# Optimization experiments

Hardware: AMD Instinct MI355X
Metric: run time of the kernel (lower is better)

The kernel has to match this reference:

```python
"""Hybrid decoder trunk: DEPTH post-norm (DeepNorm) layers, each a single adaLN-conditioned sub-layer.

Each sub-layer runs two parallel token mixers (causal multi-scale pooling; sliding-window GQA with
attention sinks) from ONE combined input projection. Each branch is widened with a SiLU gate path,
projected to D_MODEL and merged by per-channel sigmoid gates. One output projection follows.

Inputs:  x (BATCH, SEQ, D_MODEL) float32 residual stream, c (BATCH, D_MODEL) float32 conditioning.
Output:  (BATCH, SEQ, D_MODEL).
"""
import jax, jax.numpy as jnp
from jax import lax

D_MODEL = 2048
BATCH = 8
SEQ = 2048
DEPTH = 2

POOL_WINDOWS = (2, 4, 8, 16)
POOL_GROUPS = 4
POOL_GROUP_DIM = D_MODEL // 8
POOL_WIDTH = POOL_GROUPS * POOL_GROUP_DIM
MAX_POOL_WINDOW = 16
HEAD_DIM = 64
N_Q_HEADS = D_MODEL // 128
N_KV_HEADS = 4
Q_PER_KV = N_Q_HEADS // N_KV_HEADS
ATTN_WIDTH = N_Q_HEADS * HEAD_DIM
KV_WIDTH = N_KV_HEADS * HEAD_DIM
WINDOW = 128
BLOCK = 128
N_BRANCHES = 2
DEEPNORM_ALPHA = (2 * DEPTH) ** 0.25
DEEPNORM_BETA = (8 * DEPTH) ** -0.25
LN_EPS = 1e-5
OFF_PGATE = POOL_WIDTH
OFF_Q = 2 * POOL_WIDTH
OFF_K = OFF_Q + ATTN_WIDTH
OFF_V = OFF_K + KV_WIDTH
OFF_AGATE = OFF_V + KV_WIDTH
OFF_MERGE = OFF_AGATE + ATTN_WIDTH
N_IN = OFF_MERGE + N_BRANCHES * D_MODEL


def _layernorm(x, g, b):
    xf = x.astype(jnp.float32)
    mu = jnp.mean(xf, axis=-1, keepdims=True)
    var = jnp.mean(jnp.square(xf - mu), axis=-1, keepdims=True)
    return ((xf - mu) * lax.rsqrt(var + LN_EPS) * g + b).astype(x.dtype)


def _pool_mixer(p, w_grp, scale):
    """p: (B, S, POOL_WIDTH). Group g: trailing mean over POOL_WINDOWS[g] positions minus the token,
    then per-group linear map and per-channel scale."""
    B, S, _ = p.shape
    cs = jnp.cumsum(p.astype(jnp.float32), axis=1)
    cs = jnp.pad(cs, ((0, 0), (MAX_POOL_WINDOW, 0), (0, 0)))
    pos = jnp.arange(S)
    pooled = []
    for g, w in enumerate(POOL_WINDOWS):
        lo, hi = g * POOL_GROUP_DIM, (g + 1) * POOL_GROUP_DIM
        win_sum = cs[:, MAX_POOL_WINDOW:, lo:hi] - cs[:, MAX_POOL_WINDOW - w:MAX_POOL_WINDOW - w + S, lo:hi]
        count = jnp.minimum(pos + 1, w).astype(jnp.float32)[None, :, None]
        pooled.append(win_sum / count)
    pooled = jnp.concatenate(pooled, axis=-1).astype(p.dtype) - p
    pooled = pooled.reshape(B, S, POOL_GROUPS, POOL_GROUP_DIM)
    mixed = jnp.einsum('bsgc,gcd->bsgd', pooled, w_grp).reshape(B, S, POOL_WIDTH)
    return mixed * scale


def _sliding_window_attention(q, k, v, sinks):
    """Causal GQA over a trailing window of WINDOW keys with one learned sink logit per head.
    Queries in blocks of BLOCK attend to their own and the previous key block (banded).
    q: (B, S, ATTN_WIDTH); k, v: (B, S, KV_WIDTH); sinks: (N_Q_HEADS,)."""
    B, S, _ = q.shape
    nb = S // BLOCK
    qb = q.reshape(B, nb, BLOCK, N_KV_HEADS, Q_PER_KV, HEAD_DIM)
    kb = k.reshape(B, nb, BLOCK, N_KV_HEADS, HEAD_DIM)
    vb = v.reshape(B, nb, BLOCK, N_KV_HEADS, HEAD_DIM)

    def with_prev(t):
        prev = jnp.pad(t[:, :-1], ((0, 0), (1, 0), (0, 0), (0, 0), (0, 0)))
        return jnp.concatenate([prev, t], axis=2)

    kw, vw = with_prev(kb), with_prev(vb)
    scores = jnp.einsum('bnqhgd,bnkhd->bnhgqk', qb, kw).astype(jnp.float32) * (HEAD_DIM ** -0.5)
    qi = jnp.arange(BLOCK)[:, None]
    kj = jnp.arange(2 * BLOCK)[None, :]
    rel = BLOCK + qi - kj
    band = (rel >= 0) & (rel < WINDOW)
    key_pos = jnp.arange(nb)[:, None] * BLOCK - BLOCK + kj
    valid = band[None] & (key_pos >= 0)[:, None, :]
    scores = jnp.where(valid[None, :, None, None], scores, -jnp.inf)
    sink = sinks.astype(jnp.float32).reshape(N_KV_HEADS, Q_PER_KV)[None, None, :, :, None, None]
    m = jnp.maximum(jnp.max(scores, axis=-1, keepdims=True), sink)
    e = jnp.exp(scores - m)
    probs = (e / (jnp.sum(e, axis=-1, keepdims=True) + jnp.exp(sink - m))).astype(v.dtype)
    o = jnp.einsum('bnhgqk,bnkhd->bnqhgd', probs, vw)
    return o.reshape(B, S, ATTN_WIDTH)


def _layer(x, c, w_ada, b_ada, w_in, w_pool_grp, pool_scale, sinks, w_pool_up, w_attn_up, w_out, ln_g, ln_b):
    mod = jax.nn.silu(c) @ w_ada + b_ada
    shift, scale, gate = jnp.split(mod, 3, axis=-1)
    u = x * (1 + scale[:, None, :]) + shift[:, None, :]
    h = u @ w_in
    p_in, p_gate, q, k, v, a_gate, g_merge = jnp.split(
        h, [OFF_PGATE, OFF_Q, OFF_K, OFF_V, OFF_AGATE, OFF_MERGE], axis=-1)
    y_pool = _pool_mixer(p_in, w_pool_grp, pool_scale) * jax.nn.silu(p_gate)
    y_attn = _sliding_window_attention(q, k, v, sinks) * jax.nn.silu(a_gate)
    g_pool, g_attn = jnp.split(jax.nn.sigmoid(g_merge), N_BRANCHES, axis=-1)
    merged = g_pool * (y_pool @ w_pool_up) + g_attn * (y_attn @ w_attn_up)
    out = merged @ w_out
    return _layernorm(DEEPNORM_ALPHA * x + gate[:, None, :] * out, ln_g, ln_b)


def setup_inputs(seed: int = 0) -> dict:
    key = jax.random.key(seed)
    ks = jax.random.split(key, 14)
    D = D_MODEL
    f32 = jnp.float32
    nrm = lambda k, shape, s: jax.random.normal(k, shape, f32) * s
    col_scale = jnp.ones((N_IN,), f32).at[OFF_V:OFF_AGATE].set(DEEPNORM_BETA)
    return {
        "x": nrm(ks[0], (BATCH, SEQ, D), 1.0),
        "c": nrm(ks[1], (BATCH, D), 1.0),
        "w_ada": nrm(ks[2], (DEPTH, D, 3 * D), D ** -0.5),
        "b_ada": nrm(ks[3], (DEPTH, 3 * D), 0.02),
        "w_in": nrm(ks[4], (DEPTH, D, N_IN), D ** -0.5) * col_scale,
        "w_pool_grp": nrm(ks[5], (DEPTH, POOL_GROUPS, POOL_GROUP_DIM, POOL_GROUP_DIM), POOL_GROUP_DIM ** -0.5),
        "pool_scale": 1.0 + nrm(ks[6], (DEPTH, POOL_WIDTH), 0.1),
        "sinks": nrm(ks[7], (DEPTH, N_Q_HEADS), 1.0),
        "w_pool_up": nrm(ks[8], (DEPTH, POOL_WIDTH, D), POOL_WIDTH ** -0.5 * DEEPNORM_BETA),
        "w_attn_up": nrm(ks[9], (DEPTH, ATTN_WIDTH, D), ATTN_WIDTH ** -0.5 * DEEPNORM_BETA),
        "w_out": nrm(ks[10], (DEPTH, D, D), D ** -0.5 * DEEPNORM_BETA),
        "ln_g": 1.0 + nrm(ks[11], (DEPTH, D), 0.05),
        "ln_b": nrm(ks[12], (DEPTH, D), 0.02),
    }


def reference(x, c, w_ada, b_ada, w_in, w_pool_grp, pool_scale, sinks, w_pool_up, w_attn_up, w_out, ln_g, ln_b):
    for l in range(DEPTH):
        x = _layer(x, c, w_ada[l], b_ada[l], w_in[l], w_pool_grp[l], pool_scale[l], sinks[l],
                   w_pool_up[l], w_attn_up[l], w_out[l], ln_g[l], ln_b[l])
    return x
```

## Files before the change

kernel.hip:

```cpp
#include <hip/hip_runtime.h>
#include <hip/hip_cooperative_groups.h>
#include <cstdio>
namespace cg = cooperative_groups;

#ifndef MK_PER_PHASE_LAUNCH
#define MK_PER_PHASE_LAUNCH 0
#endif

#define LAS __attribute__((address_space(3)))
typedef unsigned short bf16_t;
typedef short bf16x8 __attribute__((ext_vector_type(8)));
typedef float f32x4 __attribute__((ext_vector_type(4)));
typedef unsigned u32x4 __attribute__((ext_vector_type(4)));
typedef unsigned u32x2 __attribute__((ext_vector_type(2)));

constexpr int D = 2048, NBATCH = 8, SEQ = 2048, T = NBATCH * SEQ, NIN = 8704, DEPTH = 2;
constexpr int OFF_PGATE = 1024, OFF_Q = 2048, OFF_K = 3072, OFF_V = 3328, OFF_AGATE = 3584, OFF_GP = 4608, OFF_GA = 6656;
constexpr float ALPHA = 1.41421356237f, LN_EPS = 1e-5f, LOG2E = 1.44269504089f;
constexpr int NTHREADS = 512, LDS_BYTES = 131072;

constexpr size_t WS_WIN = 0;
constexpr size_t WS_WCAT = WS_WIN + (size_t)2 * NIN * D * 2;
constexpr size_t WS_WOUT = WS_WCAT + (size_t)2 * D * D * 2;
constexpr size_t WS_WGRP = WS_WOUT + (size_t)2 * D * D * 2;
constexpr size_t WS_MOD = WS_WGRP + (size_t)2 * 4 * 256 * 256 * 2;
constexpr size_t WS_U = WS_MOD + (size_t)2 * 8 * 6144 * 4;
constexpr size_t WS_H = WS_U + (size_t)T * D * 2;
constexpr size_t WS_YCAT = WS_H + (size_t)T * NIN * 2;
constexpr size_t WS_END = WS_YCAT + (size_t)T * D * 2;

__device__ __forceinline__ unsigned cvt_pk_bf16(float lo, float hi) { unsigned r; asm volatile("v_cvt_pk_bf16_f32 %0, %1, %2" : "=v"(r) : "v"(lo), "v"(hi)); return r; }
__device__ __forceinline__ float bf_lo(unsigned w) { return __uint_as_float(w << 16); }
__device__ __forceinline__ float bf_hi(unsigned w) { return __uint_as_float(w & 0xffff0000u); }
__device__ __forceinline__ float fast_sigmoid(float x) { return __builtin_amdgcn_rcpf(1.0f + __builtin_amdgcn_exp2f(-x * LOG2E)); }

constexpr int BM = 256, BK = 64, HALF = 128, HTB = HALF * BK * 2, NXCD = 8, WGM = 8;
__device__ __forceinline__ int lds_byte(int r, int c) { const int st = (r >> 4) * 2 + (c >> 5), rr = r & 15, cc = c & 31, ob = rr * 64 + cc * 2; return st * 1024 + (ob ^ (((ob >> 9) & 1) << 5)); }
__device__ __forceinline__ void stage_rc(int b, int& R, int& C) { const int st = b / 1024, sb = b % 1024, swz = sb ^ (((sb >> 9) & 1) << 5); R = (st >> 1) * 16 + swz / 64; C = (st & 1) * 32 + (swz % 64) / 2; }
__device__ __forceinline__ int perm32(int rho) { const int n = rho >> 4, i = rho & 15; return 8 * (i >> 2) + 4 * n + (i & 3); }

struct Unit { int pm, pn; };
struct Gemm { const bf16_t* A; const bf16_t* Bt; int lda, ldb, K, a_pn_bytes; };
struct StaticOrder {
    int nM, nN, nwg, G, c;
    __device__ void init(int M, int N, int G_, int c_) { nM = M / BM; nN = N / BM; nwg = nM * nN; G = G_; c = c_; }
    __device__ bool next(int i, Unit& u) const {
        const long L = (long)i * G + c; if (L >= nwg) return false;
        int wgid = (int)L; { const int q = nwg / NXCD, r = nwg % NXCD, xcd = wgid % NXCD, off = wgid / NXCD; wgid = (xcd < r ? xcd * (q + 1) : r * (q + 1) + (xcd - r) * q) + off; }
        const int nig = WGM * nN, gid = wgid / nig, fm = gid * WGM, gsz = (nM - fm) < WGM ? (nM - fm) : WGM;
        u.pm = fm + ((wgid % nig) % gsz); u.pn = (wgid % nig) / gsz; return true;
    }
};


struct EpiH {
    static constexpr bool PERM = true, MID = false;
    bf16_t* O;
    __device__ __forceinline__ void mid(f32x4 (&)[2][2][4][2], const Unit&, int, int, int, int) const {}
    __device__ __forceinline__ void operator()(const f32x4 (&acc)[2][2][4][2], const Unit& u, int wr, int wc, int fr, int fq) const {
        const int pn = u.pn;
        const int act = (pn < 4) ? 0 : (pn < 8) ? 1 : (pn < 14) ? 0 : (pn < 18) ? 1 : 2;
        const float sc = (pn >= 8 && pn < 12) ? 0.125f : 1.0f;
        const int row0 = u.pm * BM + wr * 64 + fr, col0 = pn * BM + wc * 32 + 8 * fq;
#pragma unroll
        for (int ai = 0; ai < 2; ++ai)
#pragma unroll
            for (int m = 0; m < 4; ++m) { bf16_t* rowp = O + (size_t)(row0 + ai * HALF + m * 16) * NIN + col0;
#pragma unroll
                for (int bj = 0; bj < 2; ++bj) { f32x4 v0 = acc[ai][bj][m][0], v1 = acc[ai][bj][m][1];
                    if (act == 1) {
#pragma unroll
                        for (int j = 0; j < 4; ++j) { v0[j] = v0[j] * fast_sigmoid(v0[j]); v1[j] = v1[j] * fast_sigmoid(v1[j]); }
                    } else if (act == 2) {
#pragma unroll
                        for (int j = 0; j < 4; ++j) { v0[j] = fast_sigmoid(v0[j]); v1[j] = fast_sigmoid(v1[j]); }
                    } else { v0 = v0 * sc; v1 = v1 * sc; }
                    u32x4 w; w.x = cvt_pk_bf16(v0[0], v0[1]); w.y = cvt_pk_bf16(v0[2], v0[3]); w.z = cvt_pk_bf16(v1[0], v1[1]); w.w = cvt_pk_bf16(v1[2], v1[3]);
                    *(u32x4*)(rowp + bj * HALF) = w; } }
    }
};
struct EpiPool {
    static constexpr bool PERM = true, MID = false;
    const bf16_t* H; const float* pscale; bf16_t* Y;
    __device__ __forceinline__ void mid(f32x4 (&)[2][2][4][2], const Unit&, int, int, int, int) const {}
    __device__ __forceinline__ void operator()(const f32x4 (&acc)[2][2][4][2], const Unit& u, int wr, int wc, int fr, int fq) const {
        const int row0 = u.pm * BM + wr * 64 + fr, col0 = u.pn * BM + wc * 32 + 8 * fq;
        f32x4 ps[2][2];
#pragma unroll
        for (int bj = 0; bj < 2; ++bj) { ps[bj][0] = *(const f32x4*)(pscale + col0 + bj * HALF); ps[bj][1] = *(const f32x4*)(pscale + col0 + bj * HALF + 4); }
#pragma unroll
        for (int ai = 0; ai < 2; ++ai)
#pragma unroll
            for (int m = 0; m < 4; ++m) { const size_t r = (size_t)(row0 + ai * HALF + m * 16);
#pragma unroll
                for (int bj = 0; bj < 2; ++bj) {
                    const u32x4 g = *(const u32x4*)(H + r * NIN + OFF_PGATE + col0 + bj * HALF);
                    const f32x4 v0 = acc[ai][bj][m][0] * ps[bj][0], v1 = acc[ai][bj][m][1] * ps[bj][1];
                    u32x4 w; w.x = cvt_pk_bf16(v0[0] * bf_lo(g.x), v0[1] * bf_hi(g.x)); w.y = cvt_pk_bf16(v0[2] * bf_lo(g.y), v0[3] * bf_hi(g.y));
                    w.z = cvt_pk_bf16(v1[0] * bf_lo(g.z), v1[1] * bf_hi(g.z)); w.w = cvt_pk_bf16(v1[2] * bf_lo(g.w), v1[3] * bf_hi(g.w));
                    *(u32x4*)(Y + r * D + col0 + bj * HALF) = w; }
                asm volatile("" ::: "memory"); }
    }
};
struct EpiMerge {
    static constexpr bool PERM = true, MID = true;
    const bf16_t* H; bf16_t* O;
    __device__ __forceinline__ void mid(f32x4 (&acc)[2][2][4][2], const Unit& u, int wr, int wc, int fr, int fq) const {
        int row0 = u.pm * BM + wr * 64 + fr, col0 = u.pn * BM + wc * 32 + 8 * fq;
        asm volatile("" : "+v"(row0), "+v"(col0));
#pragma unroll
        for (int ai = 0; ai < 2; ++ai)
#pragma unroll
// ... 67 lines not shown
#define PG8_SA(b, h) (((b) * 2 + (h)) * HTB)
#define PG8_SB(b, h) ((4 + (b) * 2 + (h)) * HTB)
#define PG8_STAGE(bufoff, gbase, voff) do { _Pragma("unroll") for (int _i = 0; _i < 2; ++_i) \
        __builtin_amdgcn_global_load_lds((const unsigned*)((const char*)(gbase) + (voff)[_i]), (LAS unsigned*)(lds + (bufoff) + ldsw + _i * 8192), 16, 0, 0); } while (0)
#define PG8_LDA(dst, b, h) do { _Pragma("unroll") for (int m = 0; m < 4; ++m) _Pragma("unroll") for (int k = 0; k < 2; ++k) dst[m][k] = *(const LAS bf16x8*)(lds + PG8_SA(b, h) + aoff + m * 2048 + k * 1024); } while (0)
#define PG8_LDB(dst, b, h) do { _Pragma("unroll") for (int n = 0; n < 2; ++n) _Pragma("unroll") for (int k = 0; k < 2; ++k) dst[n][k] = *(const LAS bf16x8*)(lds + PG8_SB(b, h) + boff + n * 2048 + k * 1024); } while (0)
#define PG8_MMA(ai, bj, At, Bt) do { __builtin_amdgcn_s_setprio(1); _Pragma("unroll") for (int m = 0; m < 4; ++m) _Pragma("unroll") for (int n = 0; n < 2; ++n) _Pragma("unroll") for (int k = 0; k < 2; ++k) \
        acc[ai][bj][m][n] = __builtin_amdgcn_mfma_f32_16x16x32_bf16(Bt[n][k], At[m][k], acc[ai][bj][m][n], 0, 0, 0); __builtin_amdgcn_s_setprio(0); } while (0)
#define PG8_WAIT_V(n) asm volatile("s_waitcnt vmcnt(" #n ")" ::: "memory")
#define PG8_WAIT_L(n) asm volatile("s_waitcnt lgkmcnt(" #n ")" ::: "memory")
#define PG8_BAR __builtin_amdgcn_s_barrier()
#define PG8_SCHED __builtin_amdgcn_sched_barrier(0)
    Unit cur, nxt; int ui = 0;
    if (!S.next(0, cur)) return;
    f32x4 acc[2][2][4][2];
#pragma unroll
    for (int a = 0; a < 2; ++a)
#pragma unroll
        for (int b = 0; b < 2; ++b)
#pragma unroll
            for (int m = 0; m < 4; ++m)
#pragma unroll
                for (int n = 0; n < 2; ++n) acc[a][b][m][n] = (f32x4){0.f, 0.f, 0.f, 0.f};
    bf16x8 At[4][2], B0[2][2], B1[2][2];
    const char* cA = (const char*)g.A + (size_t)cur.pm * tstepA + (size_t)cur.pn * g.a_pn_bytes; const char* cB = (const char*)g.Bt + (size_t)cur.pn * tstepB;
    PG8_STAGE(PG8_SB(0, 0), cB, voffB); PG8_STAGE(PG8_SA(0, 0), cA, voffA); PG8_STAGE(PG8_SB(0, 1), cB + hstepB, voffB); PG8_STAGE(PG8_SA(0, 1), cA + hstepA, voffA);
    if (wr == 1) PG8_BAR;
    PG8_WAIT_V(4); PG8_BAR;
    PG8_STAGE(PG8_SB(1, 0), cB + kstep, voffB); PG8_STAGE(PG8_SA(1, 0), cA + kstep, voffA); PG8_STAGE(PG8_SB(1, 1), cB + hstepB + kstep, voffB);
    PG8_WAIT_V(6); PG8_BAR;
    for (;;) {
        const bool has_next = S.next(ui + 1, nxt);
        const char* nA = has_next ? (const char*)g.A + (size_t)nxt.pm * tstepA + (size_t)nxt.pn * g.a_pn_bytes : cA; const char* nB = has_next ? (const char*)g.Bt + (size_t)nxt.pn * tstepB : cB;
        for (int t = 0; t < nt; t += 2) {
            const bool last = (t == nt - 2);
            const char* a1 = cA + (size_t)(t + 1) * kstep;
            const char* a2 = last ? nA : cA + (size_t)(t + 2) * kstep; const char* b2 = last ? nB : cB + (size_t)(t + 2) * kstep;
            const char* a3 = a2 + kstep; const char* b3 = b2 + kstep;
            if constexpr (Epi::MID) { if (t == (nt >> 1)) E.mid(acc, cur, wr, wc, fr, fq); }
            PG8_LDB(B0, 0, 0); PG8_SCHED; PG8_LDA(At, 0, 0); PG8_STAGE(PG8_SA(1, 1), a1 + hstepA, voffA);
            PG8_WAIT_L(8); PG8_BAR; PG8_WAIT_L(0); PG8_MMA(0, 0, At, B0); PG8_BAR; PG8_SCHED;
            PG8_LDB(B1, 0, 1); PG8_STAGE(PG8_SB(0, 0), b2, voffB);
            PG8_BAR; PG8_WAIT_L(0); PG8_MMA(0, 1, At, B1); PG8_BAR;
            PG8_LDA(At, 0, 1); PG8_STAGE(PG8_SA(0, 0), a2, voffA);
            PG8_BAR; PG8_WAIT_L(0); PG8_MMA(1, 0, At, B0); PG8_BAR; PG8_SCHED;
            PG8_STAGE(PG8_SB(0, 1), b2 + hstepB, voffB);
            PG8_WAIT_V(6); PG8_BAR; PG8_MMA(1, 1, At, B1); PG8_BAR;
            PG8_LDB(B0, 1, 0); PG8_SCHED; PG8_LDA(At, 1, 0); PG8_STAGE(PG8_SA(0, 1), a2 + hstepA, voffA);
            PG8_WAIT_L(8); PG8_BAR; PG8_WAIT_L(0); PG8_MMA(0, 0, At, B0); PG8_BAR; PG8_SCHED;
            PG8_LDB(B1, 1, 1); PG8_STAGE(PG8_SB(1, 0), b3, voffB);
            PG8_BAR; PG8_WAIT_L(0); PG8_MMA(0, 1, At, B1); PG8_BAR;
            PG8_LDA(At, 1, 1); PG8_STAGE(PG8_SA(1, 0), a3, voffA);
            PG8_BAR; PG8_WAIT_L(0); PG8_MMA(1, 0, At, B0); PG8_BAR; PG8_SCHED;
            PG8_STAGE(PG8_SB(1, 1), b3 + hstepB, voffB);
            PG8_WAIT_V(6); PG8_BAR; PG8_MMA(1, 1, At, B1); PG8_BAR;
        }
        E(acc, cur, wr, wc, fr, fq);
        if (!has_next) break;
#pragma unroll
        for (int a = 0; a < 2; ++a)
#pragma unroll
            for (int b = 0; b < 2; ++b)
#pragma unroll
                for (int m = 0; m < 4; ++m)
#pragma unroll
                    for (int n = 0; n < 2; ++n) acc[a][b][m][n] = (f32x4){0.f, 0.f, 0.f, 0.f};
        cur = nxt; cA = nA; cB = nB; ++ui;
    }
    PG8_WAIT_V(0);
    if (wr == 0) PG8_BAR;
    PG8_BAR;
#undef PG8_SA
#undef PG8_SB
#undef PG8_STAGE
#undef PG8_LDA
#undef PG8_LDB
#undef PG8_MMA
#undef PG8_WAIT_V
#undef PG8_WAIT_L
#undef PG8_BAR
#undef PG8_SCHED
}

struct Args {
    const float* x; const float* c; const float* w_ada; const float* b_ada; const float* w_in; const float* w_pool_grp; const float* pool_scale;
    const float* sinks; const float* w_pool_up; const float* w_attn_up; const float* w_out; const float* ln_g; const float* ln_b;
    float* out; unsigned char* ws; int ph_lo, ph_hi;
};

__device__ void mod_item(LAS unsigned char* lds, const Args& a, int it) {
    const int tid = threadIdx.x;
    LAS float* sc = (LAS float*)lds;
    LAS float* red = (LAS float*)(lds + 65536);
    for (int i = tid; i < NBATCH * D; i += NTHREADS) { const float v = a.c[i]; sc[i] = v * fast_sigmoid(v); }
    __syncthreads();
    const int cq = tid & 15, ks = tid >> 4, l = it / 96, chunk = it % 96, col0 = chunk * 64 + cq * 4;
    const float* W = a.w_ada + (size_t)l * D * 6144 + col0;
    f32x4 acc[8];
#pragma unroll
    for (int b = 0; b < 8; ++b) acc[b] = (f32x4){0.f, 0.f, 0.f, 0.f};
#pragma unroll 4
    for (int k = ks; k < D; k += 32) { const f32x4 w = *(const f32x4*)(W + (size_t)k * 6144);
#pragma unroll
        for (int b = 0; b < 8; ++b) acc[b] += w * sc[b * D + k]; }
#pragma unroll
    for (int b = 0; b < 8; ++b) *(LAS f32x4*)(red + (ks * 8 + b) * 64 + cq * 4) = acc[b];
    __syncthreads();
    { const int b = tid >> 6, col = tid & 63; float s = 0.f;
#pragma unroll 8
      for (int k = 0; k < 32; ++k) s += red[(k * 8 + b) * 64 + col];
      float* mod = (float*)(a.ws + WS_MOD);
      mod[((size_t)l * 8 + b) * 6144 + chunk * 64 + col] = s + a.b_ada[(size_t)l * 6144 + chunk * 64 + col]; }
    __syncthreads();
}

__device__ void wt_tile(LAS unsigned char* lds, const float* src, int lds_src, bf16_t* dst, int ld_dst, int k0, int n0) {
    const int tid = threadIdx.x;
    LAS unsigned* tile = (LAS unsigned*)lds;
    const int c4 = tid & 15, r = tid >> 4;
#pragma unroll
    for (int j = 0; j < 2; ++j) { const int kp = r + 32 * j;
        const f32x4 v0 = *(const f32x4*)(src + (size_t)(k0 + 2 * kp) * lds_src + n0 + 4 * c4);
        const f32x4 v1 = *(const f32x4*)(src + (size_t)(k0 + 2 * kp + 1) * lds_src + n0 + 4 * c4);
#pragma unroll
        for (int e = 0; e < 4; ++e) tile[(4 * c4 + e) * 65 + kp] = cvt_pk_bf16(v0[e], v1[e]); }
    __syncthreads();
    const int w = tid >> 6, lane = tid & 63;
#pragma unroll
    for (int n = w; n < 64; n += 8) *(unsigned*)(dst + (size_t)(n0 + n) * ld_dst + k0 + 2 * lane) = tile[n * 65 + lane];
    __syncthreads();
}
__device__ void weights_phase(LAS unsigned char* lds, const Args& a) {
    constexpr int PER_LAYER = 3232;
    for (int id = blockIdx.x; id < 2 * PER_LAYER; id += gridDim.x) {
        const int l = id / PER_LAYER; int t = id % PER_LAYER;
        const float* src; int ls; bf16_t* dst; int ld; int k0, n0;
        if (t < 2176) { src = a.w_in + (size_t)l * D * NIN; ls = NIN; dst = (bf16_t*)(a.ws + WS_WIN) + (size_t)l * NIN * D; ld = D; n0 = (t % 136) * 64; k0 = (t / 136) * 128; }
        else if (t < 2176 + 256) { t -= 2176; src = a.w_pool_up + (size_t)l * 1024 * D; ls = D; dst = (bf16_t*)(a.ws + WS_WCAT) + (size_t)l * D * D; ld = D; n0 = (t % 32) * 64; k0 = (t / 32) * 128; }
        else if (t < 2176 + 512) { t -= 2176 + 256; src = a.w_attn_up + (size_t)l * 1024 * D; ls = D; dst = (bf16_t*)(a.ws + WS_WCAT) + (size_t)l * D * D + 1024; ld = D; n0 = (t % 32) * 64; k0 = (t / 32) * 128; }
        else if (t < 2176 + 1024) { t -= 2176 + 512; src = a.w_out + (size_t)l * D * D; ls = D; dst = (bf16_t*)(a.ws + WS_WOUT) + (size_t)l * D * D; ld = D; n0 = (t % 32) * 64; k0 = (t / 32) * 128; }
        else { t -= 2176 + 1024; const int g = t >> 3; t &= 7; src = a.w_pool_grp + ((size_t)l * 4 + g) * 65536; ls = 256; dst = (bf16_t*)(a.ws + WS_WGRP) + ((size_t)l * 4 + g) * 65536; ld = 256; n0 = (t & 3) * 64; k0 = (t >> 2) * 128; }
        wt_tile(lds, src, ls, dst, ld, k0, n0);
    }
}

__device__ void uprep_phase(const Args& a) {
    const float* mod = (const float*)(a.ws + WS_MOD);
    bf16_t* U = (bf16_t*)(a.ws + WS_U);
    for (size_t i = (size_t)blockIdx.x * NTHREADS + threadIdx.x; i < (size_t)T * D / 8; i += (size_t)gridDim.x * NTHREADS) {
        const size_t row = i >> 8; const int c8 = (int)(i & 255) * 8; const int b = (int)(row >> 11);
        const f32x4 x0 = *(const f32x4*)(a.x + row * D + c8), x1 = *(const f32x4*)(a.x + row * D + c8 + 4);
        const float* mp = mod + (size_t)b * 6144 + c8;
        const f32x4 sh0 = *(const f32x4*)(mp), sh1 = *(const f32x4*)(mp + 4), s0 = *(const f32x4*)(mp + 2048), s1 = *(const f32x4*)(mp + 2052);
        const f32x4 u0 = x0 * (s0 + 1.0f) + sh0, u1 = x1 * (s1 + 1.0f) + sh1;
        u32x4 w; w.x = cvt_pk_bf16(u0[0], u0[1]); w.y = cvt_pk_bf16(u0[2], u0[3]); w.z = cvt_pk_bf16(u1[0], u1[1]); w.w = cvt_pk_bf16(u1[2], u1[3]);
        *(u32x4*)(U + row * D + c8) = w;
    }
}

__device__ void attn_item(LAS unsigned char* lds, const bf16_t* H, bf16_t* Y, const float* sinks, int it) {
    int tid = threadIdx.x; asm volatile("" : "+v"(tid));
    const int lane = tid & 63, wave = __builtin_amdgcn_readfirstlane(tid >> 6), ln = lane & 15, g = lane >> 4;
    const int b = it >> 6, nb = (it >> 2) & 15, kvh = it & 3;
    LAS bf16_t* Ks = (LAS bf16_t*)lds;
    LAS bf16_t* Vt = (LAS bf16_t*)(lds + 36864);
#pragma unroll
    for (int j = 0; j < 4; ++j) {
        const int idx = tid + NTHREADS * j, key = idx >> 3, ch = idx & 7, s = nb * 128 - 128 + key;
        u32x4 kv = (u32x4){0u, 0u, 0u, 0u}, vv = (u32x4){0u, 0u, 0u, 0u};
        if (s >= 0) { const bf16_t* rp = H + ((size_t)b * SEQ + s) * NIN + kvh * 64 + ch * 8; kv = *(const u32x4*)(rp + OFF_K); vv = *(const u32x4*)(rp + OFF_V); }
        *(LAS u32x4*)(Ks + key * 72 + ch * 8) = kv;
        const int kk = key & 31, pos = (key & ~31) + ((kk & 15) >> 2) * 8 + (kk >> 4) * 4 + (kk & 3);
        const unsigned vw[4] = {vv.x, vv.y, vv.z, vv.w};
#pragma unroll
        for (int e = 0; e < 8; ++e) { const int d = ch * 8 + e, slot = 16 * ((d >> 2) & 3) + 4 * (d >> 4) + (d & 3);
            Vt[slot * 264 + pos] = (bf16_t)((e & 1) ? (vw[e >> 1] >> 16) : (vw[e >> 1] & 0xffffu)); }
    }
    __syncthreads();
    for (int tk = wave; tk < 16; tk += 8) {
        const int qsub = tk & 3, head = tk >> 2, hq = kvh * 4 + head, r0 = qsub * 32;
        const size_t qrow0 = (size_t)b * SEQ + nb * 128 + r0;
        bf16x8 qf[2][2];
#pragma unroll
        for (int qt = 0; qt < 2; ++qt)
#pragma unroll
            for (int kk = 0; kk < 2; ++kk) qf[qt][kk] = *(const bf16x8*)(H + (qrow0 + 16 * qt + ln) * NIN + OFF_Q + hq * 64 + 32 * kk + 8 * g);
        f32x4 s[10][2];
#pragma unroll
        for (int kt = 0; kt < 10; ++kt) { s[kt][0] = (f32x4){0.f, 0.f, 0.f, 0.f}; s[kt][1] = (f32x4){0.f, 0.f, 0.f, 0.f}; }
#pragma unroll
        for (int kt = 0; kt < 10; ++kt)
#pragma unroll
            for (int kk = 0; kk < 2; ++kk) { const bf16x8 kf = *(const LAS bf16x8*)(Ks + (r0 + 16 * kt + ln) * 72 + 32 * kk + 8 * g);
                s[kt][0] = __builtin_amdgcn_mfma_f32_16x16x32_bf16(kf, qf[0][kk], s[kt][0], 0, 0, 0);
                s[kt][1] = __builtin_amdgcn_mfma_f32_16x16x32_bf16(kf, qf[1][kk], s[kt][1], 0, 0, 0); }
        const float sink = sinks[hq];
        const int kmin = (nb == 0) ? 128 : 0;
        float inv[2], mx[2];
#pragma unroll
        for (int qt = 0; qt < 2; ++qt) {
            const int qr = 16 * qt + ln; float m = -INFINITY;
#pragma unroll
            for (int kt = 0; kt < 10; ++kt)
#pragma unroll
                for (int e = 0; e < 4; ++e) { const int kr = 16 * kt + 4 * g + e; const bool valid = (kr > qr) && (kr <= qr + 128) && (r0 + kr >= kmin);
                    const float v = valid ? s[kt][qt][e] : -INFINITY; s[kt][qt][e] = v; m = fmaxf(m, v); }
            m = fmaxf(m, __shfl_xor(m, 16)); m = fmaxf(m, __shfl_xor(m, 32)); m = fmaxf(m, sink);
            float sum = 0.f;
#pragma unroll
            for (int kt = 0; kt < 10; ++kt)
#pragma unroll
                for (int e = 0; e < 4; ++e) { const float p = __builtin_amdgcn_exp2f((s[kt][qt][e] - m) * LOG2E); s[kt][qt][e] = p; sum += p; }
            sum += __shfl_xor(sum, 16); sum += __shfl_xor(sum, 32);
            sum += __builtin_amdgcn_exp2f((sink - m) * LOG2E);
            inv[qt] = 1.0f / sum; mx[qt] = m;
        }
        f32x4 o[4][2];
#pragma unroll
        for (int dt = 0; dt < 4; ++dt) { o[dt][0] = (f32x4){0.f, 0.f, 0.f, 0.f}; o[dt][1] = (f32x4){0.f, 0.f, 0.f, 0.f}; }
#pragma unroll
        for (int pp = 0; pp < 5; ++pp) {
            bf16x8 pf[2];
#pragma unroll
            for (int qt = 0; qt < 2; ++qt) { const f32x4 p0 = s[2 * pp][qt] * inv[qt], p1 = s[2 * pp + 1][qt] * inv[qt];
                u32x4 w; w.x = cvt_pk_bf16(p0[0], p0[1]); w.y = cvt_pk_bf16(p0[2], p0[3]); w.z = cvt_pk_bf16(p1[0], p1[1]); w.w = cvt_pk_bf16(p1[2], p1[3]);
                pf[qt] = __builtin_bit_cast(bf16x8, w); }
#pragma unroll
            for (int dt = 0; dt < 4; ++dt) { const bf16x8 vf = *(const LAS bf16x8*)(Vt + (16 * dt + ln) * 264 + r0 + 32 * pp + 8 * g);
                o[dt][0] = __builtin_amdgcn_mfma_f32_16x16x32_bf16(vf, pf[0], o[dt][0], 0, 0, 0);
                o[dt][1] = __builtin_amdgcn_mfma_f32_16x16x32_bf16(vf, pf[1], o[dt][1], 0, 0, 0); }
        }
        (void)mx;
#pragma unroll
        for (int qt = 0; qt < 2; ++qt) { const size_t row = qrow0 + 16 * qt + ln;
            const bf16_t* gp = H + row * NIN + OFF_AGATE + hq * 64 + 16 * g;
            const u32x4 g0 = *(const u32x4*)gp, g1 = *(const u32x4*)(gp + 8);
            u32x4 w0, w1;
            w0.x = cvt_pk_bf16(o[0][qt][0] * bf_lo(g0.x), o[0][qt][1] * bf_hi(g0.x)); w0.y = cvt_pk_bf16(o[0][qt][2] * bf_lo(g0.y), o[0][qt][3] * bf_hi(g0.y));
            w0.z = cvt_pk_bf16(o[1][qt][0] * bf_lo(g0.z), o[1][qt][1] * bf_hi(g0.z)); w0.w = cvt_pk_bf16(o[1][qt][2] * bf_lo(g0.w), o[1][qt][3] * bf_hi(g0.w));
            w1.x = cvt_pk_bf16(o[2][qt][0] * bf_lo(g1.x), o[2][qt][1] * bf_hi(g1.x)); w1.y = cvt_pk_bf16(o[2][qt][2] * bf_lo(g1.y), o[2][qt][3] * bf_hi(g1.y));
            w1.z = cvt_pk_bf16(o[3][qt][0] * bf_lo(g1.z), o[3][qt][1] * bf_hi(g1.z)); w1.w = cvt_pk_bf16(o[3][qt][2] * bf_lo(g1.w), o[3][qt][3] * bf_hi(g1.w));
            bf16_t* yp = Y + row * D + 1024 + hq * 64 + 16 * g;
            *(u32x4*)yp = w0; *(u32x4*)(yp + 8) = w1; }
    }
    __syncthreads();
}

__device__ void pool_build(const bf16_t* H, bf16_t* P, int gidx) {
    const int lane = gidx & 63, wv = gidx >> 6;
    const int grp = wv & 3, rp = wv >> 2;
    const int run = rp * 2 + (lane >> 5), c8 = grp * 32 + (lane & 31);
    const int w = 2 << grp, t0 = run * 16, pos0 = t0 & (SEQ - 1);
    const bf16_t* hp = H + (size_t)t0 * NIN + c8 * 8;
    float sum[8];
#pragma unroll
    for (int e = 0; e < 8; ++e) sum[e] = 0.f;
    for (int j = 1; j < w; ++j) if (pos0 - j >= 0) { const u32x4 v = *(const u32x4*)(hp - (size_t)j * NIN);
        sum[0] += bf_lo(v.x); sum[1] += bf_hi(v.x); sum[2] += bf_lo(v.y); sum[3] += bf_hi(v.y); sum[4] += bf_lo(v.z); sum[5] += bf_hi(v.z); sum[6] += bf_lo(v.w); sum[7] += bf_hi(v.w); }
    for (int i = 0; i < 16; ++i) {
        const u32x4 v = *(const u32x4*)(hp + (size_t)i * NIN);
        const float cur[8] = {bf_lo(v.x), bf_hi(v.x), bf_lo(v.y), bf_hi(v.y), bf_lo(v.z), bf_hi(v.z), bf_lo(v.w), bf_hi(v.w)};
        const int cnt = min(pos0 + i + 1, w); const float rc = 1.0f / (float)cnt;
        float o[8];
#pragma unroll
        for (int e = 0; e < 8; ++e) { sum[e] += cur[e]; o[e] = sum[e] * rc - cur[e]; }
        u32x4 wv4; wv4.x = cvt_pk_bf16(o[0], o[1]); wv4.y = cvt_pk_bf16(o[2], o[3]); wv4.z = cvt_pk_bf16(o[4], o[5]); wv4.w = cvt_pk_bf16(o[6], o[7]);
        *(u32x4*)(P + (size_t)(t0 + i) * 1024 + c8 * 8) = wv4;
        if (pos0 + i - (w - 1) >= 0) { const u32x4 q = *(const u32x4*)(hp + (ptrdiff_t)(i - (w - 1)) * NIN);
            sum[0] -= bf_lo(q.x); sum[1] -= bf_hi(q.x); sum[2] -= bf_lo(q.y); sum[3] -= bf_hi(q.y); sum[4] -= bf_lo(q.z); sum[5] -= bf_hi(q.z); sum[6] -= bf_lo(q.w); sum[7] -= bf_hi(q.w); }
    }
}

__device__ void ln_phase(const float* Z, const float* lg, const float* lb, float* xout, const float* modn, bf16_t* U) {
    const int lane = threadIdx.x & 63, wave = threadIdx.x >> 6;
    for (int row = blockIdx.x * 8 + wave; row < T; row += gridDim.x * 8) {
        const float* zp = Z + (size_t)row * D + lane * 4;
        f32x4 v[8]; float s = 0.f;
#pragma unroll
        for (int j = 0; j < 8; ++j) { v[j] = *(const f32x4*)(zp + j * 256); s += (v[j][0] + v[j][1]) + (v[j][2] + v[j][3]); }
#pragma unroll
        for (int o = 1; o < 64; o <<= 1) s += __shfl_xor(s, o);
        const float mean = s * (1.0f / D); float q = 0.f;
#pragma unroll
        for (int j = 0; j < 8; ++j) { const f32x4 d = v[j] - mean; q += (d[0] * d[0] + d[1] * d[1]) + (d[2] * d[2] + d[3] * d[3]); }
#pragma unroll
        for (int o = 1; o < 64; o <<= 1) q += __shfl_xor(q, o);
        const float rstd = 1.0f / sqrtf(q * (1.0f / D) + LN_EPS);
        const int b = row >> 11;
#pragma unroll
        for (int j = 0; j < 8; ++j) { const int col = lane * 4 + j * 256;
            const f32x4 gg = *(const f32x4*)(lg + col), bb = *(const f32x4*)(lb + col);
            const f32x4 y = (v[j] - mean) * rstd * gg + bb;
            *(f32x4*)(xout + (size_t)row * D + col) = y;
            if (U) { const float* mp = modn + (size_t)b * 6144 + col; const f32x4 sh = *(const f32x4*)mp, sc = *(const f32x4*)(mp + 2048);
                const f32x4 u = y * (sc + 1.0f) + sh; u32x2 w; w.x = cvt_pk_bf16(u[0], u[1]); w.y = cvt_pk_bf16(u[2], u[3]);
                *(u32x2*)(U + (size_t)row * D + col) = w; } }
    }
}

constexpr int N_PHASES = 2 + 6 * DEPTH;
__global__ void __launch_bounds__(NTHREADS, 2) fwd_megakernel(Args a) {
    extern __shared__ __attribute__((aligned(16))) unsigned char lds_raw[];
    LAS unsigned char* lds = (LAS unsigned char*)lds_raw;
    cg::grid_group grid = cg::this_grid();
    const int lo = a.ph_lo, hi = a.ph_hi;
#ifndef PH_MASK
#define PH_MASK 0xff
#endif
#define IN(k) (lo <= (k) && (k) < hi)
#define EN(i) ((PH_MASK >> (i)) & 1)
#define SEAM(k) do { if ((k) + 1 < hi) grid.sync(); } while (0)
    unsigned char* ws = a.ws;
    bf16_t* Hb = (bf16_t*)(ws + WS_H); float* Zb = (float*)(ws + WS_H);
    bf16_t* Ub = (bf16_t*)(ws + WS_U); bf16_t* Pb = (bf16_t*)(ws + WS_U); bf16_t* Mb = (bf16_t*)(ws + WS_U);
    bf16_t* Yb = (bf16_t*)(ws + WS_YCAT);
    const float* mod = (const float*)(ws + WS_MOD);

    if (EN(0) && IN(0)) {
        for (int it = blockIdx.x; it < 192; it += gridDim.x) mod_item(lds, a, it);
        weights_phase(lds, a);
        SEAM(0);
    }
    if (EN(1) && IN(1)) { uprep_phase(a); SEAM(1); }
    for (int l = 0; l < DEPTH; ++l) {
        const int pb = 2 + 6 * l;
        if (EN(2) && IN(pb + 0)) {
            Gemm g{Ub, (const bf16_t*)(ws + WS_WIN) + (size_t)l * NIN * D, D, D, D, 0};
            StaticOrder S; S.init(T, NIN, gridDim.x, blockIdx.x);
            EpiH E{Hb};
            gemm_phase<EpiH>(lds, g, S, E);
            SEAM(pb + 0);
        }
        if (EN(3) && IN(pb + 1)) {
            for (int it = blockIdx.x; it < 512; it += gridDim.x) attn_item(lds, Hb, Yb, a.sinks + l * 16, it);
            for (int gi = blockIdx.x * NTHREADS + threadIdx.x; gi < 131072; gi += gridDim.x * NTHREADS) pool_build(Hb, Pb, gi);
            SEAM(pb + 1);
        }
        if (EN(4) && IN(pb + 2)) {
            Gemm g{Pb, (const bf16_t*)(ws + WS_WGRP) + (size_t)l * 4 * 65536, 1024, 256, 256, 512};
            StaticOrder S; S.init(T, 1024, gridDim.x, blockIdx.x);
            EpiPool E{Hb, a.pool_scale + l * 1024, Yb};
            gemm_phase<EpiPool>(lds, g, S, E);
            SEAM(pb + 2);
        }
        if (EN(5) && IN(pb + 3)) {
            Gemm g{Yb, (const bf16_t*)(ws + WS_WCAT) + (size_t)l * D * D, D, D, D, 0};
            StaticOrder S; S.init(T, D, gridDim.x, blockIdx.x);
            EpiMerge E{Hb, Mb};
            gemm_phase<EpiMerge>(lds, g, S, E);
            SEAM(pb + 3);
        }
        if (EN(6) && IN(pb + 4)) {
            Gemm g{Mb, (const bf16_t*)(ws + WS_WOUT) + (size_t)l * D * D, D, D, D, 0};
            StaticOrder S; S.init(T, D, gridDim.x, blockIdx.x);
            EpiZ E{l == 0 ? a.x : a.out, mod + (size_t)l * 8 * 6144 + 4096, Zb};
            gemm_phase<EpiZ>(lds, g, S, E);
            SEAM(pb + 4);
        }
        if (EN(7) && IN(pb + 5)) {
            ln_phase(Zb, a.ln_g + l * D, a.ln_b + l * D, a.out, mod + (size_t)(l + 1) * 8 * 6144, (l + 1 < DEPTH) ? Ub : nullptr);
            SEAM(pb + 5);
        }
    }
#undef IN
#undef SEAM
}

extern "C" void kernel_launch(void* const* d_in, const int* in_sizes, int n_in, void* d_out, int out_size, void* d_ws, size_t ws_size, hipStream_t stream) {
    static int grid = 0;
    if (grid == 0) {
        if (n_in != 13 || in_sizes[0] != T * D || out_size != T * D || ws_size < WS_END) {
            fprintf(stderr, "kernel_launch: unexpected problem (n_in %d, in0 %d, out %d, ws %zu, need %zu); nothing launched\n", n_in, n_in > 0 ? in_sizes[0] : -1, out_size, ws_size, (size_t)WS_END);
            grid = -1; return; }
        int dev = 0, cus = 0, per_cu = 0;
        if (hipGetDevice(&dev) != hipSuccess || hipDeviceGetAttribute(&cus, hipDeviceAttributeMultiprocessorCount, dev) != hipSuccess) { grid = -1; return; }
        if (hipFuncSetAttribute((const void*)fwd_megakernel, hipFuncAttributeMaxDynamicSharedMemorySize, LDS_BYTES) != hipSuccess) { fprintf(stderr, "kernel_launch: hipFuncSetAttribute failed\n"); grid = -1; return; }
        if (hipOccupancyMaxActiveBlocksPerMultiprocessor(&per_cu, (const void*)fwd_megakernel, NTHREADS, LDS_BYTES) != hipSuccess || per_cu < 1) { fprintf(stderr, "kernel_launch: occupancy query says %d blocks per CU\n", per_cu); grid = -1; return; }
        grid = cus;
    }
    if (grid < 0) return;
    Args a{};
    a.x = (const float*)d_in[0]; a.c = (const float*)d_in[1]; a.w_ada = (const float*)d_in[2]; a.b_ada = (const float*)d_in[3]; a.w_in = (const float*)d_in[4];
    a.w_pool_grp = (const float*)d_in[5]; a.pool_scale = (const float*)d_in[6]; a.sinks = (const float*)d_in[7]; a.w_pool_up = (const float*)d_in[8];
    a.w_attn_up = (const float*)d_in[9]; a.w_out = (const float*)d_in[10]; a.ln_g = (const float*)d_in[11]; a.ln_b = (const float*)d_in[12];
    a.out = (float*)d_out; a.ws = (unsigned char*)d_ws;
#if MK_PER_PHASE_LAUNCH
    for (int p = 0; p < N_PHASES; ++p) {
        a.ph_lo = p; a.ph_hi = p + 1;
        void* args[] = {&a};
        hipError_t e = hipLaunchCooperativeKernel((const void*)fwd_megakernel, dim3(grid), dim3(NTHREADS), args, LDS_BYTES, stream);
        if (e != hipSuccess) { fprintf(stderr, "kernel_launch: cooperative launch failed: %s\n", hipGetErrorString(e)); return; }
    }
#else
    a.ph_lo = 0; a.ph_hi = N_PHASES;
    void* args[] = {&a};
    hipError_t e = hipLaunchCooperativeKernel((const void*)fwd_megakernel, dim3(grid), dim3(NTHREADS), args, LDS_BYTES, stream);
    if (e != hipSuccess) fprintf(stderr, "kernel_launch: cooperative launch failed: %s (grid %d)\n", hipGetErrorString(e), grid);
#endif
}
```

Measured before the change: 2.611 ms.

## Replace grid.sync with hierarchical per-XCD atomic barrier and batch LN/uprep loads

Swaps the cooperative-groups grid.sync at phase seams for a custom two-level barrier. Blocks first synchronise within their XCD through agent-scope atomic counters, then one leader per XCD joins a top-level counter. The aim is to cut the cost of grid-wide synchronisation across the ~13 phase boundaries. Separately, uprep issues four iterations' loads before computing, and layernorm handles two rows per wave to expose more memory-level parallelism. The change also adds workspace and LDS slots for barrier state and timeout logic, which bring spin and correctness risk, plus probe macros for duplicating phases and extra syncs.

```diff
diff --git a/kernel.hip b/kernel.hip
--- a/kernel.hip
+++ b/kernel.hip
@@ -2,10 +2,6 @@
 #include <hip/hip_cooperative_groups.h>
 #include <cstdio>
 namespace cg = cooperative_groups;
-
-#ifndef MK_PER_PHASE_LAUNCH
-#define MK_PER_PHASE_LAUNCH 0
-#endif
 
 #define LAS __attribute__((address_space(3)))
 typedef unsigned short bf16_t;
@@ -17,7 +13,7 @@
 constexpr int D = 2048, NBATCH = 8, SEQ = 2048, T = NBATCH * SEQ, NIN = 8704, DEPTH = 2;
 constexpr int OFF_PGATE = 1024, OFF_Q = 2048, OFF_K = 3072, OFF_V = 3328, OFF_AGATE = 3584, OFF_GP = 4608, OFF_GA = 6656;
 constexpr float ALPHA = 1.41421356237f, LN_EPS = 1e-5f, LOG2E = 1.44269504089f;
-constexpr int NTHREADS = 512, LDS_BYTES = 131072;
+constexpr int NTHREADS = 512, LDS_MAIN = 131072, LDS_BYTES = LDS_MAIN + 16;
 
 constexpr size_t WS_WIN = 0;
 constexpr size_t WS_WCAT = WS_WIN + (size_t)2 * NIN * D * 2;
@@ -27,7 +23,8 @@
 constexpr size_t WS_U = WS_MOD + (size_t)2 * 8 * 6144 * 4;
 constexpr size_t WS_H = WS_U + (size_t)T * D * 2;
 constexpr size_t WS_YCAT = WS_H + (size_t)T * NIN * 2;
-constexpr size_t WS_END = WS_YCAT + (size_t)T * D * 2;
+constexpr size_t WS_BAR = WS_YCAT + (size_t)T * D * 2;
+constexpr size_t WS_END = WS_BAR + 16384;
 
 __device__ __forceinline__ unsigned cvt_pk_bf16(float lo, float hi) { unsigned r; asm volatile("v_cvt_pk_bf16_f32 %0, %1, %2" : "=v"(r) : "v"(lo), "v"(hi)); return r; }
 __device__ __forceinline__ float bf_lo(unsigned w) { return __uint_as_float(w << 16); }
@@ -261,6 +258,67 @@
 #undef PG8_SCHED
 }
 
+#define XB_TMO      128
+#define XB_XCNT(j)  (256  + 64 * (j))
+#define XB_XSUB(j)  (1280 + 64 * (j))
+#define XB_XGEN(j)  (2304 + 64 * (j))
+#define XB_TOP      3328
+#define XB_TOPGEN   3392
+#define XCD_BAR_WORDS 3456
+#define XB_SPIN_CAP (1u << 18)
+__device__ __forceinline__ unsigned xb_ld(unsigned* p)              { return __hip_atomic_load(p, __ATOMIC_RELAXED, __HIP_MEMORY_SCOPE_AGENT); }
+__device__ __forceinline__ unsigned xb_add(unsigned* p, unsigned v) { return __hip_atomic_fetch_add(p, v, __ATOMIC_RELAXED, __HIP_MEMORY_SCOPE_AGENT); }
+__device__ __forceinline__ unsigned xb_xcc_id() { return (unsigned)__builtin_amdgcn_s_getreg((3 << 11) | 20) & 0xFu; }
+#define XB_SPIN(cond, bar) do { unsigned _sp = 0; while (cond) { __builtin_amdgcn_s_sleep(1); \
+    if ((++_sp & 255u) == 0u) { if (xb_ld(&(bar)[XB_TMO])) break; if (_sp > XB_SPIN_CAP) { atomicAdd(&(bar)[XB_TMO], 1u); break; } } } } while (0)
+struct XcdBarrier { unsigned* bar; unsigned x; volatile LAS unsigned* st; };
+__device__ __forceinline__ XcdBarrier xcd_barrier_post(unsigned* bar, volatile LAS unsigned* st) {
+    XcdBarrier b; b.bar = bar; b.x = xb_xcc_id(); b.st = st;
+    if (threadIdx.x == 0) (void)xb_add(&bar[XB_XCNT(b.x)], 1u);
+    return b;
+}
+__device__ __forceinline__ void xcd_barrier_complete(unsigned* bar, unsigned x, unsigned& nloc, unsigned& nx) {
+    const unsigned G = gridDim.x * gridDim.y * gridDim.z;
+    unsigned sum, cnt, mine, sp = 0u;
+    for (;;) {
+        sum = 0u; cnt = 0u; mine = 0u;
+#pragma unroll
+        for (unsigned j = 0; j < 16; ++j) { const unsigned c = xb_ld(&bar[XB_XCNT(j)]); sum += c; cnt += (c > 0u) ? 1u : 0u; mine = (j == x) ? c : mine; }
+        if (sum == G) break;
+        __builtin_amdgcn_s_sleep(1);
+        if ((++sp & 255u) == 0u) { if (xb_ld(&bar[XB_TMO])) break; if (sp > XB_SPIN_CAP) { atomicAdd(&bar[XB_TMO], 1u); break; } }
+    }
+    nloc = mine > 0u ? mine : 1u; nx = cnt > 0u ? cnt : 1u;
+}
+__device__ __forceinline__ void xcd_barrier(const XcdBarrier& b) {
+    asm volatile("s_waitcnt vmcnt(0)" ::: "memory");
+    __syncthreads();
+    if (threadIdx.x == 0) {
+        unsigned* bar = b.bar;
+        __builtin_amdgcn_s_waitcnt(0);
+        unsigned nloc = b.st[0], nx = b.st[1];
+        if (nloc == 0u) { xcd_barrier_complete(bar, b.x, nloc, nx); b.st[0] = nloc; b.st[1] = nx; }
+        const unsigned old = xb_add(&bar[XB_XSUB(b.x)], 1u);
+        const unsigned gen = old / nloc;
+        if (old + 1u == (gen + 1u) * nloc) {
+            __builtin_amdgcn_fence(__ATOMIC_RELEASE, "agent");
+            asm volatile("s_waitcnt vmcnt(0)" ::: "memory");
+            const unsigned og = xb_add(&bar[XB_TOP], 1u);
+            const unsigned tg = og / nx;
+            if (og + 1u == (tg + 1u) * nx) xb_add(&bar[XB_TOPGEN], 1u);
+            else XB_SPIN(xb_ld(&bar[XB_TOPGEN]) == tg, bar);
+            __builtin_amdgcn_fence(__ATOMIC_ACQUIRE, "agent");
+            xb_add(&bar[XB_XGEN(b.x)], 1u);
+            asm volatile("s_waitcnt vmcnt(0)" ::: "memory");
+        } else {
+            XB_SPIN(xb_ld(&bar[XB_XGEN(b.x)]) == gen, bar);
+            __builtin_amdgcn_fence(__ATOMIC_ACQUIRE, "agent");
+            asm volatile("s_waitcnt vmcnt(0)" ::: "memory");
+        }
+    }
+    __syncthreads();
+}
+
 struct Args {
     const float* x; const float* c; const float* w_ada; const float* b_ada; const float* w_in; const float* w_pool_grp; const float* pool_scale;
     const float* sinks; const float* w_pool_up; const float* w_attn_up; const float* w_out; const float* ln_g; const float* ln_b;
@@ -324,16 +382,22 @@
 }
 
 __device__ void uprep_phase(const Args& a) {
-    const float* mod = (const float*)(a.ws + WS_MOD);
-    bf16_t* U = (bf16_t*)(a.ws + WS_U);
-    for (size_t i = (size_t)blockIdx.x * NTHREADS + threadIdx.x; i < (size_t)T * D / 8; i += (size_t)gridDim.x * NTHREADS) {
-        const size_t row = i >> 8; const int c8 = (int)(i & 255) * 8; const int b = (int)(row >> 11);
-        const f32x4 x0 = *(const f32x4*)(a.x + row * D + c8), x1 = *(const f32x4*)(a.x + row * D + c8 + 4);
-        const float* mp = mod + (size_t)b * 6144 + c8;
-        const f32x4 sh0 = *(const f32x4*)(mp), sh1 = *(const f32x4*)(mp + 4), s0 = *(const f32x4*)(mp + 2048), s1 = *(const f32x4*)(mp + 2052);
-        const f32x4 u0 = x0 * (s0 + 1.0f) + sh0, u1 = x1 * (s1 + 1.0f) + sh1;
-        u32x4 w; w.x = cvt_pk_bf16(u0[0], u0[1]); w.y = cvt_pk_bf16(u0[2], u0[3]); w.z = cvt_pk_bf16(u1[0], u1[1]); w.w = cvt_pk_bf16(u1[2], u1[3]);
-        *(u32x4*)(U + row * D + c8) = w;
+    const float* __restrict__ mod = (const float*)(a.ws + WS_MOD);
+    bf16_t* __restrict__ U = (bf16_t*)(a.ws + WS_U);
+    const float* __restrict__ X = a.x;
+    const size_t stride = (size_t)gridDim.x * NTHREADS;
+    for (size_t i0 = (size_t)blockIdx.x * NTHREADS + threadIdx.x; i0 < (size_t)T * D / 8; i0 += 4 * stride) {
+        f32x4 x0[4], x1[4];
+#pragma unroll
+        for (int j = 0; j < 4; ++j) { const size_t i = i0 + j * stride; if (i < (size_t)T * D / 8) { x0[j] = *(const f32x4*)(X + i * 8); x1[j] = *(const f32x4*)(X + i * 8 + 4); } }
+#pragma unroll
+        for (int j = 0; j < 4; ++j) { const size_t i = i0 + j * stride; if (i < (size_t)T * D / 8) {
+            const size_t row = i >> 8; const int c8 = (int)(i & 255) * 8; const int b = (int)(row >> 11);
+            const float* mp = mod + (size_t)b * 6144 + c8;
+            const f32x4 sh0 = *(const f32x4*)(mp), sh1 = *(const f32x4*)(mp + 4), s0 = *(const f32x4*)(mp + 2048), s1 = *(const f32x4*)(mp + 2052);
+            const f32x4 u0 = x0[j] * (s0 + 1.0f) + sh0, u1 = x1[j] * (s1 + 1.0f) + sh1;
+            u32x4 w; w.x = cvt_pk_bf16(u0[0], u0[1]); w.y = cvt_pk_bf16(u0[2], u0[3]); w.z = cvt_pk_bf16(u1[0], u1[1]); w.w = cvt_pk_bf16(u1[2], u1[3]);
+            *(u32x4*)(U + i * 8) = w; } }
     }
 }
 
@@ -450,30 +514,42 @@
     }
 }
 
-__device__ void ln_phase(const float* Z, const float* lg, const float* lb, float* xout, const float* modn, bf16_t* U) {
-    const int lane = threadIdx.x & 63, wave = threadIdx.x >> 6;
-    for (int row = blockIdx.x * 8 + wave; row < T; row += gridDim.x * 8) {
-        const float* zp = Z + (size_t)row * D + lane * 4;
-        f32x4 v[8]; float s = 0.f;
-#pragma unroll
-        for (int j = 0; j < 8; ++j) { v[j] = *(const f32x4*)(zp + j * 256); s += (v[j][0] + v[j][1]) + (v[j][2] + v[j][3]); }
-#pragma unroll
-        for (int o = 1; o < 64; o <<= 1) s += __shfl_xor(s, o);
-        const float mean = s * (1.0f / D); float q = 0.f;
-#pragma unroll
-        for (int j = 0; j < 8; ++j) { const f32x4 d = v[j] - mean; q += (d[0] * d[0] + d[1] * d[1]) + (d[2] * d[2] + d[3] * d[3]); }
-#pragma unroll
-        for (int o = 1; o < 64; o <<= 1) q += __shfl_xor(q, o);
-        const float rstd = 1.0f / sqrtf(q * (1.0f / D) + LN_EPS);
-        const int b = row >> 11;
-#pragma unroll
-        for (int j = 0; j < 8; ++j) { const int col = lane * 4 + j * 256;
-            const f32x4 gg = *(const f32x4*)(lg + col), bb = *(const f32x4*)(lb + col);
-            const f32x4 y = (v[j] - mean) * rstd * gg + bb;
-            *(f32x4*)(xout + (size_t)row * D + col) = y;
-            if (U) { const float* mp = modn + (size_t)b * 6144 + col; const f32x4 sh = *(const f32x4*)mp, sc = *(const f32x4*)(mp + 2048);
-                const f32x4 u = y * (sc + 1.0f) + sh; u32x2 w; w.x = cvt_pk_bf16(u[0], u[1]); w.y = cvt_pk_bf16(u[2], u[3]);
-                *(u32x2*)(U + (size_t)row * D + col) = w; } }
+__device__ void ln_phase(const float* __restrict__ Z, const float* __restrict__ lg, const float* __restrict__ lb, float* __restrict__ xout, const float* __restrict__ modn, bf16_t* __restrict__ U) {
+    int tid = threadIdx.x; asm volatile("" : "+v"(tid));
+    const int lane = tid & 63, wave = tid >> 6;
+    const int rstride = gridDim.x * 8;
+    for (int row0 = blockIdx.x * 8 + wave; row0 < T; row0 += 2 * rstride) {
+        f32x4 v[2][8]; float s[2] = {0.f, 0.f};
+        const bool has1 = (row0 + rstride) < T;
+#pragma unroll
+        for (int r = 0; r < 2; ++r) { const int row = (r && has1) ? row0 + rstride : row0; const float* zp = Z + (size_t)row * D + lane * 4;
+#pragma unroll
+            for (int j = 0; j < 8; ++j) v[r][j] = *(const f32x4*)(zp + j * 256); }
+#pragma unroll
+        for (int r = 0; r < 2; ++r)
+#pragma unroll
+            for (int j = 0; j < 8; ++j) s[r] += (v[r][j][0] + v[r][j][1]) + (v[r][j][2] + v[r][j][3]);
+#pragma unroll
+        for (int o = 1; o < 64; o <<= 1) { s[0] += __shfl_xor(s[0], o); s[1] += __shfl_xor(s[1], o); }
+        float mean[2], q[2] = {0.f, 0.f}, rstd[2];
+#pragma unroll
+        for (int r = 0; r < 2; ++r) { mean[r] = s[r] * (1.0f / D);
+#pragma unroll
+            for (int j = 0; j < 8; ++j) { const f32x4 d = v[r][j] - mean[r]; q[r] += (d[0] * d[0] + d[1] * d[1]) + (d[2] * d[2] + d[3] * d[3]); } }
+#pragma unroll
+        for (int o = 1; o < 64; o <<= 1) { q[0] += __shfl_xor(q[0], o); q[1] += __shfl_xor(q[1], o); }
+#pragma unroll
+        for (int r = 0; r < 2; ++r) rstd[r] = 1.0f / sqrtf(q[r] * (1.0f / D) + LN_EPS);
+#pragma unroll
+        for (int r = 0; r < 2; ++r) { if (r && !has1) break; const int row = row0 + r * rstride; const int b = row >> 11;
+#pragma unroll
+            for (int j = 0; j < 8; ++j) { const int col = lane * 4 + j * 256;
+                const f32x4 gg = *(const f32x4*)(lg + col), bb = *(const f32x4*)(lb + col);
+                const f32x4 y = (v[r][j] - mean[r]) * rstd[r] * gg + bb;
+                *(f32x4*)(xout + (size_t)row * D + col) = y;
+                if (U) { const float* mp = modn + (size_t)b * 6144 + col; const f32x4 sh = *(const f32x4*)mp, sc = *(const f32x4*)(mp + 2048);
+                    const f32x4 u = y * (sc + 1.0f) + sh; u32x2 w; w.x = cvt_pk_bf16(u[0], u[1]); w.y = cvt_pk_bf16(u[2], u[3]);
+                    *(u32x2*)(U + (size_t)row * D + col) = w; } } }
     }
 }
 
@@ -488,55 +564,69 @@
 #endif
 #define IN(k) (lo <= (k) && (k) < hi)
 #define EN(i) ((PH_MASK >> (i)) & 1)
-#define SEAM(k) do { if ((k) + 1 < hi) grid.sync(); } while (0)
+#ifndef PROBE_DUP
+#define PROBE_DUP -1
+#endif
+#ifndef PROBE_SYNCS
+#define PROBE_SYNCS 0
+#endif
+#define REPS(k) for (int rep_ = 0; rep_ < ((PROBE_DUP == (k)) ? 2 : 1); ++rep_)
+    unsigned* barw = (unsigned*)(a.ws + WS_BAR);
+    volatile LAS unsigned* bst = (volatile LAS unsigned*)(lds + LDS_MAIN);
+    if (blockIdx.x == 0) for (int i = threadIdx.x; i < XCD_BAR_WORDS; i += NTHREADS) barw[i] = 0u;
+    if (threadIdx.x == 0) { bst[0] = 0u; bst[1] = 0u; }
+    __syncthreads();
+    XcdBarrier xbar; xbar.bar = barw; xbar.x = 0; xbar.st = bst;
+#define SEAM(k) do { if ((k) + 1 < hi) { if ((k) == 0) { grid.sync(); xbar = xcd_barrier_post(barw, bst); } else xcd_barrier(xbar); } } while (0)
     unsigned char* ws = a.ws;
     bf16_t* Hb = (bf16_t*)(ws + WS_H); float* Zb = (float*)(ws + WS_H);
     bf16_t* Ub = (bf16_t*)(ws + WS_U); bf16_t* Pb = (bf16_t*)(ws + WS_U); bf16_t* Mb = (bf16_t*)(ws + WS_U);
     bf16_t* Yb = (bf16_t*)(ws + WS_YCAT);
     const float* mod = (const float*)(ws + WS_MOD);
 
-    if (EN(0) && IN(0)) {
+    REPS(0) if (EN(0) && IN(0)) {
         for (int it = blockIdx.x; it < 192; it += gridDim.x) mod_item(lds, a, it);
         weights_phase(lds, a);
         SEAM(0);
     }
-    if (EN(1) && IN(1)) { uprep_phase(a); SEAM(1); }
+    REPS(1) if (EN(1) && IN(1)) { uprep_phase(a); SEAM(1); }
+    for (int i_ = 0; i_ < PROBE_SYNCS; ++i_) xcd_barrier(xbar);
     for (int l = 0; l < DEPTH; ++l) {
         const int pb = 2 + 6 * l;
-        if (EN(2) && IN(pb + 0)) {
+        REPS(pb + 0) if (EN(2) && IN(pb + 0)) {
             Gemm g{Ub, (const bf16_t*)(ws + WS_WIN) + (size_t)l * NIN * D, D, D, D, 0};
             StaticOrder S; S.init(T, NIN, gridDim.x, blockIdx.x);
             EpiH E{Hb};
             gemm_phase<EpiH>(lds, g, S, E);
             SEAM(pb + 0);
         }
-        if (EN(3) && IN(pb + 1)) {
+        REPS(pb + 1) if (EN(3) && IN(pb + 1)) {
             for (int it = blockIdx.x; it < 512; it += gridDim.x) attn_item(lds, Hb, Yb, a.sinks + l * 16, it);
             for (int gi = blockIdx.x * NTHREADS + threadIdx.x; gi < 131072; gi += gridDim.x * NTHREADS) pool_build(Hb, Pb, gi);
             SEAM(pb + 1);
         }
-        if (EN(4) && IN(pb + 2)) {
+        REPS(pb + 2) if (EN(4) && IN(pb + 2)) {
             Gemm g{Pb, (const bf16_t*)(ws + WS_WGRP) + (size_t)l * 4 * 65536, 1024, 256, 256, 512};
             StaticOrder S; S.init(T, 1024, gridDim.x, blockIdx.x);
             EpiPool E{Hb, a.pool_scale + l * 1024, Yb};
             gemm_phase<EpiPool>(lds, g, S, E);
             SEAM(pb + 2);
         }
-        if (EN(5) && IN(pb + 3)) {
+        REPS(pb + 3) if (EN(5) && IN(pb + 3)) {
             Gemm g{Yb, (const bf16_t*)(ws + WS_WCAT) + (size_t)l * D * D, D, D, D, 0};
             StaticOrder S; S.init(T, D, gridDim.x, blockIdx.x);
             EpiMerge E{Hb, Mb};
             gemm_phase<EpiMerge>(lds, g, S, E);
             SEAM(pb + 3);
         }
-        if (EN(6) && IN(pb + 4)) {
+        REPS(pb + 4) if (EN(6) && IN(pb + 4)) {
             Gemm g{Mb, (const bf16_t*)(ws + WS_WOUT) + (size_t)l * D * D, D, D, D, 0};
             StaticOrder S; S.init(T, D, gridDim.x, blockIdx.x);
             EpiZ E{l == 0 ? a.x : a.out, mod + (size_t)l * 8 * 6144 + 4096, Zb};
             gemm_phase<EpiZ>(lds, g, S, E);
             SEAM(pb + 4);
         }
-        if (EN(7) && IN(pb + 5)) {
+        REPS(pb + 5) if (EN(7) && IN(pb + 5)) {
             ln_phase(Zb, a.ln_g + l * D, a.ln_b + l * D, a.out, mod + (size_t)(l + 1) * 8 * 6144, (l + 1 < DEPTH) ? Ub : nullptr);
             SEAM(pb + 5);
         }
@@ -563,17 +653,8 @@
     a.w_pool_grp = (const float*)d_in[5]; a.pool_scale = (const float*)d_in[6]; a.sinks = (const float*)d_in[7]; a.w_pool_up = (const float*)d_in[8];
     a.w_attn_up = (const float*)d_in[9]; a.w_out = (const float*)d_in[10]; a.ln_g = (const float*)d_in[11]; a.ln_b = (const float*)d_in[12];
     a.out = (float*)d_out; a.ws = (unsigned char*)d_ws;
-#if MK_PER_PHASE_LAUNCH
-    for (int p = 0; p < N_PHASES; ++p) {
-        a.ph_lo = p; a.ph_hi = p + 1;
-        void* args[] = {&a};
-        hipError_t e = hipLaunchCooperativeKernel((const void*)fwd_megakernel, dim3(grid), dim3(NTHREADS), args, LDS_BYTES, stream);
-        if (e != hipSuccess) { fprintf(stderr, "kernel_launch: cooperative launch failed: %s\n", hipGetErrorString(e)); return; }
-    }
-#else
     a.ph_lo = 0; a.ph_hi = N_PHASES;
     void* args[] = {&a};
     hipError_t e = hipLaunchCooperativeKernel((const void*)fwd_megakernel, dim3(grid), dim3(NTHREADS), args, LDS_BYTES, stream);
     if (e != hipSuccess) fprintf(stderr, "kernel_launch: cooperative launch failed: %s (grid %d)\n", hipGetErrorString(e), grid);
-#endif
-}
+}
```

New measurement: 2.345 ms. 10.2% less time.
